# Kernel optimization log

Measured on AMD Instinct MI355X. Metric: run time of the kernel, lower is better.

## Reference

```python
import math
import jax, jax.numpy as jnp
from jax import lax
import numpy as np

D_MODEL = 1024
BATCH = 8
SEQ = 2048
DEPTH = 2

MOBA_HEADS = 8
HEAD_DIM = 64
MOBA_BLOCK = 256
MOBA_TOPK = 3
MOBA_Q_CHUNK = 16
MLA_HEADS = 8
MLA_Q_LORA = 384
MLA_KV_LORA = 256
MLA_NOPE = 64
MLA_ROPE = 32
MLA_V = 64
ROPE_THETA = 10000.0
DIFF_HEADS = 4
DIFF_QK = 64
DIFF_V = 2 * DIFF_QK
PLE_DIM = 256
Q_BLOCK = 128
NORM_EPS = 1e-5
NEG = -1e30

MOBA_W = MOBA_HEADS * HEAD_DIM
MLA_W = MLA_HEADS * MLA_V
DIFF_W = DIFF_HEADS * DIFF_V
DIFF_QK_W = DIFF_HEADS * 2 * DIFF_QK
IN_SIZES = (MOBA_W, MOBA_W, MOBA_W, MOBA_W,
            MLA_Q_LORA, MLA_KV_LORA, MLA_ROPE, MLA_W,
            DIFF_QK_W, DIFF_QK_W, DIFF_W, DIFF_W)
IN_WIDTH = sum(IN_SIZES)
N_BRANCH = 3
ALPHA = (2 * DEPTH) ** 0.25
BETA = (8 * DEPTH) ** -0.25


def _split_points():
    return [int(v) for v in np.cumsum(np.array(IN_SIZES))[:-1]]


def _alibi_slopes():
    n = MOBA_HEADS + DIFF_HEADS
    s = 2.0 ** (-8.0 * (np.arange(n) + 1) / n)
    diff_idx = np.arange(DIFF_HEADS) * (n // DIFF_HEADS)
    moba_idx = np.setdiff1d(np.arange(n), diff_idx)
    return (jnp.asarray(s[moba_idx], dtype=jnp.float32),
            jnp.asarray(s[diff_idx], dtype=jnp.float32))


def _rmsnorm(x, g, eps=1e-6):
    xf = x.astype(jnp.float32)
    y = xf * lax.rsqrt(jnp.mean(xf * xf, axis=-1, keepdims=True) + eps)
    return (y * g.astype(jnp.float32)).astype(x.dtype)


def _layernorm(x, g, b):
    xf = x.astype(jnp.float32)
    mu = jnp.mean(xf, axis=-1, keepdims=True)
    var = jnp.mean(jnp.square(xf - mu), axis=-1, keepdims=True)
    y = (xf - mu) * lax.rsqrt(var + NORM_EPS)
    return (y * g.astype(jnp.float32) + b.astype(jnp.float32)).astype(x.dtype)


def _rope(t, pos):
    d = t.shape[-1]
    freqs = ROPE_THETA ** (-jnp.arange(0, d, 2, dtype=jnp.float32) / d)
    ang = pos.astype(jnp.float32)[:, None] * freqs[None, :]
    cos, sin = jnp.cos(ang), jnp.sin(ang)
    tf = t.astype(jnp.float32)
    t1, t2 = tf[..., : d // 2], tf[..., d // 2:]
    return jnp.concatenate([t1 * cos - t2 * sin, t1 * sin + t2 * cos], axis=-1).astype(t.dtype)


def _split_heads(t, n):
    B, S, _ = t.shape
    return t.reshape(B, S, n, -1).transpose(0, 2, 1, 3)


def _merge_heads(t):
    B, H, S, d = t.shape
    return t.transpose(0, 2, 1, 3).reshape(B, S, H * d)


def moba_attention(q, k, v, slopes):
    B, H, S, dh = q.shape
    blk = MOBA_BLOCK
    nb = -(-S // blk)
    s_pad = nb * blk
    padw = ((0, 0), (0, 0), (0, s_pad - S), (0, 0))
    kp = jnp.pad(k, padw)
    vp = jnp.pad(v, padw)
    kb = kp.reshape(B, H, nb, blk, dh)
    vb = vp.reshape(B, H, nb, blk, dh)
    kmean = jnp.mean(kb.astype(jnp.float32), axis=3)
    pos = jnp.arange(S)
    gate = jnp.einsum('bhsd,bhnd->bhsn', q.astype(jnp.float32), kmean)
    past = jnp.arange(nb)[None, :] < (pos // blk)[:, None]
    gate = jnp.where(past, gate, -jnp.inf)
    kk = min(MOBA_TOPK, nb)
    _, sel = lax.top_k(gate, kk)

    C = MOBA_Q_CHUNK
    nc = S // C
    qc = q.reshape(B, H, nc, C, dh).transpose(2, 0, 1, 3, 4)
    selc = sel.reshape(B, H, nc, C, kk).transpose(2, 0, 1, 3, 4)
    bi = jnp.arange(B)[:, None, None, None]
    hi = jnp.arange(H)[None, :, None, None]
    scale = dh ** -0.5
    offs = jnp.arange(blk)

    def one(args):
        qi, si, c = args
        qpos = c * C + jnp.arange(C)
        ob = (c * C) // blk
        kg = kb[bi, hi, si]
        vg = vb[bi, hi, si]
        s_sel = jnp.einsum('bhqd,bhqjkd->bhqjk', qi, kg).astype(jnp.float32) * scale
        kpos_sel = si[..., None] * blk + offs
        dist_sel = (qpos[None, None, :, None, None] - kpos_sel).astype(jnp.float32)
        s_sel = s_sel - slopes[None, :, None, None, None] * dist_sel
        valid = jnp.arange(kk)[None, :] < (qpos // blk)[:, None]
        s_sel = jnp.where(valid[None, None, :, :, None], s_sel, NEG)
        ko = lax.dynamic_slice_in_dim(kp, ob * blk, blk, axis=2)
        vo = lax.dynamic_slice_in_dim(vp, ob * blk, blk, axis=2)
        dist_own = (qpos[:, None] - (ob * blk + offs)[None, :]).astype(jnp.float32)
        s_own = jnp.einsum('bhqd,bhkd->bhqk', qi, ko).astype(jnp.float32) * scale
        s_own = s_own - slopes[None, :, None, None] * dist_own
        s_own = jnp.where(dist_own >= 0, s_own, NEG)
        s_all = jnp.concatenate([s_sel.reshape(B, H, C, kk * blk), s_own], axis=-1)
        pr = jax.nn.softmax(s_all, axis=-1).astype(v.dtype)
        p_sel = pr[..., : kk * blk].reshape(B, H, C, kk, blk)
        p_own = pr[..., kk * blk:]
        return (jnp.einsum('bhqjk,bhqjkd->bhqd', p_sel, vg)
                + jnp.einsum('bhqk,bhkd->bhqd', p_own, vo))

    out = lax.map(one, (qc, selc, jnp.arange(nc)))
    return out.transpose(1, 2, 0, 3, 4).reshape(B, H, S, dh)


def mla_attention(q, k, v):
    B, H, S, dq = q.shape
    nq = S // Q_BLOCK
    scale = dq ** -0.5
    qb = q.reshape(B, H, nq, Q_BLOCK, dq).transpose(2, 0, 1, 3, 4)
    kpos = jnp.arange(S)

    def one(args):
        qi, i = args
        qpos = i * Q_BLOCK + jnp.arange(Q_BLOCK)
        s = jnp.einsum('bhqd,bhkd->bhqk', qi, k).astype(jnp.float32) * scale
        s = jnp.where(kpos[None, :] <= qpos[:, None], s, NEG)
        pr = jax.nn.softmax(s, axis=-1).astype(v.dtype)
        return jnp.einsum('bhqk,bhkd->bhqd', pr, v)

    out = lax.map(one, (qb, jnp.arange(nq)))
    return out.transpose(1, 2, 0, 3, 4).reshape(B, H, S, -1)


def diff_attention(q, k, v, slopes, lam):
    B, H, S = q.shape[:3]
    nq = S // Q_BLOCK
    scale = DIFF_QK ** -0.5
    qb = q.reshape(B, H, nq, Q_BLOCK, 2, DIFF_QK).transpose(2, 0, 1, 3, 4, 5)
    kpos = jnp.arange(S)

    def one(args):
        qi, i = args
        qpos = i * Q_BLOCK + jnp.arange(Q_BLOCK)
        dist = (qpos[:, None] - kpos[None, :]).astype(jnp.float32)
        s = jnp.einsum('bhqcd,bhkcd->bhcqk', qi, k).astype(jnp.float32) * scale
        s = s - slopes[None, :, None, None, None] * dist
        s = jnp.where(dist >= 0, s, NEG)
        pr = jax.nn.softmax(s, axis=-1)
        a = (pr[:, :, 0] - lam * pr[:, :, 1]).astype(v.dtype)
        return jnp.einsum('bhqk,bhkd->bhqd', a, v)

    out = lax.map(one, (qb, jnp.arange(nq)))
    return out.transpose(1, 2, 0, 3, 4).reshape(B, H, S, -1)


def _layer(x, p_i, li, w_in, gq, gkv, w_uq, w_ukv, lam_p, subln_g, w_a, w_b, w_c,
           w_m, b_m, w_o, ln_g, ln_b, w_pg, w_p, slopes_a, slopes_c):
    B, S, D = x.shape
    pos = jnp.arange(S)
    h = x @ w_in
    (a_q, a_k, a_v, a_z, b_cq, b_ckv, b_kr, b_z,
     c_q, c_k, c_v, c_z) = jnp.split(h, _split_points(), axis=-1)

    ya = moba_attention(_split_heads(a_q, MOBA_HEADS), _split_heads(a_k, MOBA_HEADS),
                        _split_heads(a_v, MOBA_HEADS), slopes_a)
    ya = _merge_heads(ya) * jax.nn.silu(a_z)

    cq = _rmsnorm(b_cq, gq)
    ckv = _rmsnorm(b_ckv, gkv)
    qh = _split_heads(cq @ w_uq, MLA_HEADS)
    q_b = jnp.concatenate([qh[..., :MLA_NOPE], _rope(qh[..., MLA_NOPE:], pos)], axis=-1)
    kvh = _split_heads(ckv @ w_ukv, MLA_HEADS)
    k_rope = _rope(b_kr[:, None], pos)
    k_b = jnp.concatenate([kvh[..., :MLA_NOPE],
                           jnp.broadcast_to(k_rope, (B, MLA_HEADS, S, MLA_ROPE))], axis=-1)
    yb = mla_attention(q_b, k_b, kvh[..., MLA_NOPE:])
    yb = _merge_heads(yb) * jax.nn.silu(b_z)

    lam_init = 0.8 - 0.6 * math.exp(-0.3 * li)
    lf = lam_p.astype(jnp.float32)
    lam = (jnp.exp(jnp.sum(lf[0] * lf[1])) - jnp.exp(jnp.sum(lf[2] * lf[3])) + lam_init)
    qc = c_q.reshape(B, S, DIFF_HEADS, 2, DIFF_QK).transpose(0, 2, 1, 3, 4)
    kc = c_k.reshape(B, S, DIFF_HEADS, 2, DIFF_QK).transpose(0, 2, 1, 3, 4)
    yc = diff_attention(qc, kc, _split_heads(c_v, DIFF_HEADS), slopes_c, lam)
    yc = _rmsnorm(yc, subln_g, eps=1e-5) * (1.0 - lam_init)
    yc = _merge_heads(yc) * jax.nn.silu(c_z)

    g = jax.nn.sigmoid(x @ w_m + b_m)
    ga, gb, gc = jnp.split(g, N_BRANCH, axis=-1)
    merged = ga * (ya @ w_a) + gb * (yb @ w_b) + gc * (yc @ w_c)
    out = merged @ w_o

    r = ALPHA * x + out
    r = r + jax.nn.sigmoid(r @ w_pg) * (p_i @ w_p)
    return _layernorm(r, ln_g, ln_b)


def setup_inputs(seed: int = 0) -> dict:
    key = jax.random.key(seed)
    ks = jax.random.split(key, 20)
    f32 = jnp.float32

    def nrm(k, shape, scale):
        return jax.random.normal(k, shape, f32) * scale

    L, D = DEPTH, D_MODEL
    return {
        'x': nrm(ks[0], (BATCH, SEQ, D), 1.0),
        'p': nrm(ks[1], (L, BATCH, SEQ, PLE_DIM), 1.0),
        'w_in': nrm(ks[2], (L, D, IN_WIDTH), D ** -0.5),
        'mla_q_norm_g': 1.0 + nrm(ks[3], (L, MLA_Q_LORA), 0.01),
        'mla_kv_norm_g': 1.0 + nrm(ks[4], (L, MLA_KV_LORA), 0.01),
        'mla_w_uq': nrm(ks[5], (L, MLA_Q_LORA, MLA_HEADS * (MLA_NOPE + MLA_ROPE)), MLA_Q_LORA ** -0.5),
        'mla_w_ukv': nrm(ks[6], (L, MLA_KV_LORA, MLA_HEADS * (MLA_NOPE + MLA_V)), MLA_KV_LORA ** -0.5),
        'diff_lambda': nrm(ks[7], (L, 4, DIFF_QK), 0.1),
        'diff_subln_g': 1.0 + nrm(ks[8], (L, DIFF_V), 0.01),
        'w_branch_a': nrm(ks[9], (L, MOBA_W, D), BETA * MOBA_W ** -0.5),
        'w_branch_b': nrm(ks[10], (L, MLA_W, D), BETA * MLA_W ** -0.5),
        'w_branch_c': nrm(ks[11], (L, DIFF_W, D), BETA * DIFF_W ** -0.5),
        'w_merge': nrm(ks[12], (L, D, N_BRANCH * D), D ** -0.5),
        'b_merge': nrm(ks[13], (L, N_BRANCH * D), 0.01),
        'w_out': nrm(ks[14], (L, D, D), BETA * D ** -0.5),
        'ln_g': 1.0 + nrm(ks[15], (L, D), 0.01),
        'ln_b': nrm(ks[16], (L, D), 0.01),
        'w_ple_gate': nrm(ks[17], (L, D, D), D ** -0.5),
        'w_ple': nrm(ks[18], (L, PLE_DIM, D), BETA * PLE_DIM ** -0.5),
    }


def reference(x, p, w_in, mla_q_norm_g, mla_kv_norm_g, mla_w_uq, mla_w_ukv, diff_lambda,
              diff_subln_g, w_branch_a, w_branch_b, w_branch_c, w_merge, b_merge, w_out,
              ln_g, ln_b, w_ple_gate, w_ple):
    slopes_a, slopes_c = _alibi_slopes()
    h = x
    for i in range(DEPTH):
        h = _layer(h, p[i], i, w_in[i], mla_q_norm_g[i], mla_kv_norm_g[i], mla_w_uq[i],
                   mla_w_ukv[i], diff_lambda[i], diff_subln_g[i], w_branch_a[i], w_branch_b[i],
                   w_branch_c[i], w_merge[i], b_merge[i], w_out[i], ln_g[i], ln_b[i],
                   w_ple_gate[i], w_ple[i], slopes_a, slopes_c)
    return h
```

## Files before the change

kernel.hip:

```cpp
#include <hip/hip_runtime.h>
#include <hip/hip_cooperative_groups.h>
#include <cstdio>
#include <cstdint>
namespace cg = cooperative_groups;
#ifndef REP_ATT
#define REP_ATT 1
#endif
#ifndef REP_P1
#define REP_P1 1
#endif
#ifndef REP_P0
#define REP_P0 1
#endif

#define LAS __attribute__((address_space(3)))
#define DI __device__ __forceinline__
typedef unsigned short bf16_t;
typedef short bf16x8 __attribute__((ext_vector_type(8)));
typedef short s16x4 __attribute__((ext_vector_type(4)));
typedef float f32x2 __attribute__((ext_vector_type(2)));
typedef float f32x4 __attribute__((ext_vector_type(4)));
typedef float f32x16 __attribute__((ext_vector_type(16)));
typedef unsigned u32x4 __attribute__((ext_vector_type(4)));
typedef unsigned u32x2 __attribute__((ext_vector_type(2)));
typedef __bf16 bf16x2_t __attribute__((ext_vector_type(2)));

constexpr int M = 16384, D = 1024, SEQ = 2048, HM = 8192;
constexpr int HP = 2304;
constexpr int NH1 = 5376;
constexpr int NWIN = 8448;
constexpr float LOG2E = 1.4426950408889634f;
constexpr float QS64 = 0.125f * LOG2E;
constexpr float QS96 = 0.10206207261596575f * LOG2E;
constexpr float ALPHA = 1.4142135623730951f;
constexpr int C_AZ = 0, C_BZ = 512, C_CZ = 1024, C_CKV = 1536, C_CQL = 1792;
constexpr size_t HM_AQ = (size_t)18 * 1048576, HM_AK = (size_t)22 * 1048576, HM_AV = (size_t)26 * 1048576, HM_CQ = (size_t)30 * 1048576, HM_CK = (size_t)34 * 1048576, HM_CV = (size_t)38 * 1048576;

constexpr size_t MiB = 1048576;
constexpr size_t WS_CTL = 0, WS_XB = 2 * MiB, WS_WT = 34 * MiB, WS_PB = 60 * MiB, WS_Y = 68 * MiB, WS_H = 116 * MiB, WS_MLA = 200 * MiB, WS_END = 232 * MiB;
constexpr size_t CTL_BAR = 16384, CTL_LAM = 4096, CTL_ROPE = 65536, CTL_KMP = 384 * 1024, CTL_STQ = 640 * 1024, CTL_STKV = 1152 * 1024;
constexpr size_t OFF_WIN = 0, OFF_WUQ = 8650752, OFF_WUKV = 8945664, OFF_WABC = 9207808, OFF_WO = 10780672, OFF_WPG = 11829248, OFF_WP = 12877824;
constexpr int LDS_BYTES = 132 * 1024, LDS_IDX = 131072;

DI int opaque_s(int v) { asm volatile("" : "+s"(v)); return v; }
DI int opaque_tid() { int t = threadIdx.x; asm volatile("" : "+v"(t)); return t; }
DI unsigned pk2(float lo, float hi) { f32x2 v = {lo, hi}; bf16x2_t b = __builtin_convertvector(v, bf16x2_t); return __builtin_bit_cast(unsigned, b); }
DI float bflo(unsigned w) { return __uint_as_float(w << 16); }
DI float bfhi(unsigned w) { return __uint_as_float(w & 0xffff0000u); }
DI float bf2f(bf16_t b) { return __uint_as_float((unsigned)b << 16); }
DI bf16_t f2bf(float f) { return (bf16_t)(pk2(f, 0.f) & 0xffffu); }
DI float sigm(float x) { return __builtin_amdgcn_rcpf(1.f + __builtin_amdgcn_exp2f(-x * LOG2E)); }
DI float silu(float x) { return x * sigm(x); }
DI u32x4 pack8(const f32x4 a, const f32x4 b) { u32x4 w; w.x = pk2(a[0], a[1]); w.y = pk2(a[2], a[3]); w.z = pk2(b[0], b[1]); w.w = pk2(b[2], b[3]); return w; }
DI void unpack8(const u32x4 w, f32x4& a, f32x4& b) { a = (f32x4){bflo(w.x), bfhi(w.x), bflo(w.y), bfhi(w.y)}; b = (f32x4){bflo(w.z), bfhi(w.z), bflo(w.w), bfhi(w.w)}; }

namespace pg8 {
constexpr int BM = 256, BK = 64, HALF = 128, HTB = HALF * BK * 2, NXCD = 8, WGM = 8;
__host__ __device__ __forceinline__ int lds_byte(int r, int c) { const int st = (r >> 4) * 2 + (c >> 5), rr = r & 15, cc = c & 31, ob = rr * 64 + cc * 2; return st * 1024 + (ob ^ (((ob >> 9) & 1) << 5)); }
__host__ __device__ __forceinline__ void stage_rc(int b, int& R, int& C) { const int st = b / 1024, sb = b % 1024, swz = sb ^ (((sb >> 9) & 1) << 5); R = (st >> 1) * 16 + swz / 64; C = (st & 1) * 32 + (swz % 64) / 2; }
__host__ __device__ __forceinline__ int perm32(int rho) { const int n = rho >> 4, i = rho & 15; return 8 * (i >> 2) + 4 * n + (i & 3); }

struct Unit { int pm, pn; };
struct Gemm { const bf16_t* A; const bf16_t* Bt; int lda, K; };

struct StaticOrder {
    int nM, nN, nwg, G, c;
    DI void init(int M_, int N_, int G_, int c_) { nM = M_ / BM; nN = N_ / BM; nwg = nM * nN; G = G_; c = c_; }
    DI bool next(int i, Unit& u) const {
        const long L = (long)i * G + c; if (L >= nwg) return false;
        int wgid = (int)L; { const int q = nwg / NXCD, r = nwg % NXCD, xcd = wgid % NXCD, off = wgid / NXCD; wgid = (xcd < r ? xcd * (q + 1) : r * (q + 1) + (xcd - r) * q) + off; }
        const int nig = WGM * nN, gid = wgid / nig, fm = gid * WGM, gsz = (nM - fm) < WGM ? (nM - fm) : WGM;
        u.pm = fm + ((wgid % nig) % gsz); u.pn = (wgid % nig) / gsz; return true;
    }
};
struct ListOrder {
    int lo, hi, nN, c, G;
    DI bool next(int i, Unit& u) const {
        int k0 = 0; if (c < lo) k0 = (lo - c + G - 1) / G;
        const int idx = c + (k0 + i) * G; if (idx >= hi) return false;
        const int loc = idx - lo; u.pm = loc / nN; u.pn = loc % nN; return true;
    }
};
struct MergeOrder {
    int c, G;
    DI bool next(int i, Unit& u) const {
        const int tile = c + (i / 3) * G, br = i % 3; if (tile >= 256) return false;
        u.pm = br * 64 + (tile >> 2); u.pn = br * 4 + (tile & 3); return true;
    }
};

template <class Epi, class Sched>
DI void gemm_phase(LAS unsigned char* lds, const Gemm g, const Sched& S, const Epi& E) {
    const int tid = opaque_tid(), wid = __builtin_amdgcn_readfirstlane(tid >> 6), lane = tid & 63, wr = wid >> 2, wc = wid & 3, fr = lane & 15, fq = lane >> 4;
    const int K = g.K, nt = K / BK, lda = g.lda;
    unsigned voffA[2], voffB[2];
#pragma unroll
    for (int i = 0; i < 2; ++i) { int R, C; stage_rc(tid * 16 + i * 8192, R, C); const int Rb = (R & ~31) + perm32(R & 31);
        voffA[i] = (unsigned)(R * lda + C) * 2u; voffB[i] = (unsigned)(Rb * K + C) * 2u; }
    const size_t kstep = (size_t)(BK * 2);
    const size_t hstepA = (size_t)HALF * lda * 2, hstepB = (size_t)HALF * K * 2;
    const size_t tstepA = 2 * hstepA, tstepB = 2 * hstepB;
    const unsigned ldsw = (unsigned)wid * 1024u;
    const int aoff = lds_byte(wr * 64 + fr, fq * 8), boff = lds_byte(wc * 32 + fr, fq * 8);
#define PG8_SA(b, h) (((b) * 2 + (h)) * HTB)
#define PG8_SB(b, h) ((4 + (b) * 2 + (h)) * HTB)
#define PG8_STAGE(bufoff, gbase, voff) do { _Pragma("unroll") for (int _i = 0; _i < 2; ++_i) \
        __builtin_amdgcn_global_load_lds((const unsigned*)((const char*)(gbase) + (voff)[_i]), (LAS unsigned*)(lds + (bufoff) + ldsw + _i * 8192), 16, 0, 0); } while (0)
#define PG8_LDA(dst, b, h) do { _Pragma("unroll") for (int m = 0; m < 4; ++m) _Pragma("unroll") for (int k = 0; k < 2; ++k) dst[m][k] = *(const LAS bf16x8*)(lds + PG8_SA(b, h) + aoff + m * 2048 + k * 1024); } while (0)
#define PG8_LDB(dst, b, h) do { _Pragma("unroll") for (int n = 0; n < 2; ++n) _Pragma("unroll") for (int k = 0; k < 2; ++k) dst[n][k] = *(const LAS bf16x8*)(lds + PG8_SB(b, h) + boff + n * 2048 + k * 1024); } while (0)
#define PG8_MMA(ai, bj, At, Bt) do { __builtin_amdgcn_s_setprio(1); _Pragma("unroll") for (int m = 0; m < 4; ++m) _Pragma("unroll") for (int n = 0; n < 2; ++n) _Pragma("unroll") for (int k = 0; k < 2; ++k) \
        acc[ai][bj][m][n] = __builtin_amdgcn_mfma_f32_16x16x32_bf16(Bt[n][k], At[m][k], acc[ai][bj][m][n], 0, 0, 0); __builtin_amdgcn_s_setprio(0); } while (0)
#define PG8_WAIT_V(n) asm volatile("s_waitcnt vmcnt(" #n ")" ::: "memory")
#define PG8_WAIT_L(n) asm volatile("s_waitcnt lgkmcnt(" #n ")" ::: "memory")
#define PG8_BAR __builtin_amdgcn_s_barrier()
#define PG8_SCHED __builtin_amdgcn_sched_barrier(0)
    Unit cur, nxt; int ui = 0;
    if (!S.next(0, cur)) return;
    f32x4 acc[2][2][4][2];
#pragma unroll
    for (int a = 0; a < 2; ++a)
#pragma unroll
        for (int b = 0; b < 2; ++b)
#pragma unroll
            for (int m = 0; m < 4; ++m)
#pragma unroll
                for (int n = 0; n < 2; ++n) acc[a][b][m][n] = (f32x4){0.f, 0.f, 0.f, 0.f};
    bf16x8 At[4][2], B0[2][2], B1[2][2];
    const char* cA = (const char*)g.A + (size_t)cur.pm * tstepA; const char* cB = (const char*)g.Bt + (size_t)cur.pn * tstepB;
    PG8_STAGE(PG8_SB(0, 0), cB, voffB); PG8_STAGE(PG8_SB(0, 1), cB + hstepB, voffB); PG8_STAGE(PG8_SA(0, 0), cA, voffA); PG8_STAGE(PG8_SA(0, 1), cA + hstepA, voffA);
    if (wr == 1) PG8_BAR;
    PG8_WAIT_V(2); PG8_BAR;
    PG8_STAGE(PG8_SB(1, 0), cB + kstep, voffB); PG8_STAGE(PG8_SA(1, 0), cA + kstep, voffA); PG8_STAGE(PG8_SB(1, 1), cB + hstepB + kstep, voffB);
    PG8_WAIT_V(6); PG8_BAR;
    for (;;) {
        const bool has_next = S.next(ui + 1, nxt);
        const char* nA = has_next ? (const char*)g.A + (size_t)nxt.pm * tstepA : cA; const char* nB = has_next ? (const char*)g.Bt + (size_t)nxt.pn * tstepB : cB;
#pragma nounroll
        for (int t = 0; t < nt; t += 2) {
            const bool last = (t == nt - 2);
            const char* a1 = cA + (size_t)(t + 1) * kstep;
            const char* a2 = last ? nA : cA + (size_t)(t + 2) * kstep; const char* b2 = last ? nB : cB + (size_t)(t + 2) * kstep;
            const char* a3 = a2 + kstep; const char* b3 = b2 + kstep;
            PG8_LDB(B0, 0, 0); PG8_LDB(B1, 0, 1); PG8_SCHED; PG8_LDA(At, 0, 0); PG8_STAGE(PG8_SA(1, 1), a1 + hstepA, voffA);
            PG8_WAIT_V(8); PG8_WAIT_L(0); PG8_BAR; PG8_MMA(0, 0, At, B0); PG8_MMA(0, 1, At, B1); PG8_BAR; PG8_SCHED;
            PG8_LDA(At, 0, 1); PG8_STAGE(PG8_SB(0, 0), b2, voffB); PG8_STAGE(PG8_SB(0, 1), b2 + hstepB, voffB); PG8_STAGE(PG8_SA(0, 0), a2, voffA);
            PG8_WAIT_V(8); PG8_WAIT_L(0); PG8_BAR; PG8_MMA(1, 0, At, B0); PG8_MMA(1, 1, At, B1); PG8_BAR; PG8_SCHED;
            PG8_LDB(B0, 1, 0); PG8_LDB(B1, 1, 1); PG8_SCHED; PG8_LDA(At, 1, 0); PG8_STAGE(PG8_SA(0, 1), a2 + hstepA, voffA);
            PG8_WAIT_V(8); PG8_WAIT_L(0); PG8_BAR; PG8_MMA(0, 0, At, B0); PG8_MMA(0, 1, At, B1); PG8_BAR; PG8_SCHED;
            PG8_LDA(At, 1, 1); PG8_STAGE(PG8_SB(1, 0), b3, voffB); PG8_STAGE(PG8_SB(1, 1), b3 + hstepB, voffB); PG8_STAGE(PG8_SA(1, 0), a3, voffA);
            PG8_WAIT_V(8); PG8_WAIT_L(0); PG8_BAR; PG8_MMA(1, 0, At, B0); PG8_MMA(1, 1, At, B1); PG8_BAR; PG8_SCHED;
        }
        if (wr == 0) PG8_BAR;
        E(acc, cur, wr, wc, fr, fq);
        if (!has_next) break;
#pragma unroll
        for (int a = 0; a < 2; ++a)
#pragma unroll
            for (int b = 0; b < 2; ++b)
#pragma unroll
                for (int m = 0; m < 4; ++m)
#pragma unroll
                    for (int n = 0; n < 2; ++n) acc[a][b][m][n] = (f32x4){0.f, 0.f, 0.f, 0.f};
        cur = nxt; cA = nA; cB = nB; ++ui;
        if (wr == 1) PG8_BAR;
    }
    PG8_WAIT_V(0);
    PG8_BAR;
#undef PG8_SA
#undef PG8_SB
#undef PG8_STAGE
#undef PG8_LDA
#undef PG8_LDB
#undef PG8_MMA
#undef PG8_WAIT_V
#undef PG8_WAIT_L
#undef PG8_BAR
#undef PG8_SCHED
}
typedef f32x4 Acc[2][2][4][2];

struct EpiH {
    bf16_t* H; bf16_t* KB; float* KMP; float* STQ; float* STKV; const float* rope;
    DI void operator()(const Acc& acc, const Unit& u, int wr, int wc, int fr, int fq) const {
        const int row0 = u.pm * BM + wr * 64 + fr;
        {
            const int pn = u.pn; bf16_t* base; int hw = 0, cseg;
            if (pn < 6) { base = H + (pn < 2 ? HM_AQ : pn < 4 ? HM_AK : HM_AV); hw = 64; cseg = (pn & 1) * 256; }
            else if (pn < 10) { base = H + (pn < 8 ? C_AZ : C_BZ); cseg = (pn & 1) * 256; }
            else if (pn < 16) { base = H + (pn < 12 ? HM_CQ : pn < 14 ? HM_CK : HM_CV); hw = 128; cseg = (pn & 1) * 256; }
            else if (pn < 18) { base = H + C_CZ; cseg = (pn & 1) * 256; }
            else { base = H + C_CKV; cseg = (pn - 18) * 256; }
            const int bl = u.pm >> 3, s0 = (u.pm & 7) * 256 + wr * 64 + fr;
#pragma unroll
            for (int bj = 0; bj < 2; ++bj) { const int cs = cseg + bj * HALF + wc * 32 + 8 * fq;
                bf16_t* colp; size_t pitch;
                if (hw == 64) { colp = base + ((size_t)(bl * 8 + (cs >> 6)) * SEQ) * 64 + (cs & 63); pitch = 64; }
                else if (hw == 128) { colp = base + ((size_t)(bl * 4 + (cs >> 7)) * SEQ) * 128 + (cs & 127); pitch = 128; }
                else { colp = base + (size_t)bl * SEQ * HP + cs; pitch = HP; }
#pragma unroll
                for (int ai = 0; ai < 2; ++ai)
#pragma unroll
                    for (int m = 0; m < 4; ++m) *(u32x4*)(colp + (size_t)(s0 + ai * HALF + m * 16) * pitch) = pack8(acc[ai][bj][m][0], acc[ai][bj][m][1]); }
        }
        if (u.pn == 2 || u.pn == 3) {
            float* dst = KMP + (size_t)(u.pm * 2 + wr) * 512 + (u.pn - 2) * 256 + wc * 32 + 8 * fq;
#pragma unroll
            for (int bj = 0; bj < 2; ++bj)
#pragma unroll
                for (int n = 0; n < 2; ++n) { f32x4 s = (f32x4){0.f, 0.f, 0.f, 0.f};
#pragma unroll
                    for (int ai = 0; ai < 2; ++ai)
#pragma unroll
                        for (int m = 0; m < 4; ++m) s += acc[ai][bj][m][n];
#pragma unroll
                    for (int e = 0; e < 4; ++e) { float v = s[e]; v += __shfl_xor(v, 1); v += __shfl_xor(v, 2); v += __shfl_xor(v, 4); v += __shfl_xor(v, 8); s[e] = v; }
                    if (fr == 0) *(f32x4*)(dst + bj * HALF + 4 * n) = s; }
        }
        if (u.pn >= 18) {
#pragma unroll
            for (int ai = 0; ai < 2; ++ai)
#pragma unroll
                for (int m = 0; m < 4; ++m) { const int row = row0 + ai * HALF + m * 16; float ss = 0.f;
#pragma unroll
                    for (int bj = 0; bj < 2; ++bj) { if (u.pn == 20 && bj == 1) continue;
#pragma unroll
                        for (int n = 0; n < 2; ++n) { const f32x4 x = acc[ai][bj][m][n]; ss += (x[0] * x[0] + x[1] * x[1]) + (x[2] * x[2] + x[3] * x[3]); } }
                    ss += __shfl_xor(ss, 16); ss += __shfl_xor(ss, 32);
                    if (fq == 0) { if (u.pn == 18) STKV[(size_t)row * 4 + wc] = ss; else STQ[(size_t)row * 8 + (u.pn - 19) * 4 + wc] = ss; }
                    if (u.pn == 20 && wc == 0) {
                        const int pos = row & (SEQ - 1); f32x4 o[2];
#pragma unroll
                        for (int n = 0; n < 2; ++n) { const f32x4 cs = *(const f32x4*)(rope + ((size_t)pos * 16 + 4 * fq + 2 * n) * 2); const f32x4 t = acc[ai][1][m][n];
                            o[n] = (f32x4){t[0] * cs[0] - t[1] * cs[1], t[0] * cs[1] + t[1] * cs[0], t[2] * cs[2] - t[3] * cs[3], t[2] * cs[3] + t[3] * cs[2]}; }
                        const u32x4 w = pack8(o[0], o[1]);
#pragma unroll
                        for (int h = 0; h < 8; ++h) *(u32x4*)(KB + ((size_t)((row >> 11) * 8 + h) * SEQ + pos) * 96 + 64 + 8 * fq) = w;
                    }
                }
        }
    }
};
template <int MODE> struct EpiUp {
    bf16_t* QB; bf16_t* KB; bf16_t* VB; const float* ST; const float* rope;
    DI void operator()(const Acc& acc, const Unit& u, int wr, int wc, int fr, int fq) const {
        const int row0 = u.pm * BM + wr * 64 + fr;
#pragma unroll
        for (int ai = 0; ai < 2; ++ai)
#pragma unroll
            for (int m = 0; m < 4; ++m) { const int row = row0 + ai * HALF + m * 16; float sc;
                if (MODE == 0) { const f32x4 a = *(const f32x4*)(ST + (size_t)row * 8), b = *(const f32x4*)(ST + (size_t)row * 8 + 4);
                    sc = __builtin_amdgcn_rsqf(((a[0] + a[1]) + (a[2] + a[3]) + (b[0] + b[1]) + (b[2] + b[3])) * (1.f / 384.f) + 1e-6f) * QS96; }
                else { const f32x4 a = *(const f32x4*)(ST + (size_t)row * 4); sc = __builtin_amdgcn_rsqf(((a[0] + a[1]) + (a[2] + a[3])) * (1.f / 256.f) + 1e-6f); }
                const int pos = row & (SEQ - 1);
#pragma unroll
                for (int bj = 0; bj < 2; ++bj) { const int c0 = u.pn * BM + bj * HALF + wc * 32 + 8 * fq;
                    f32x4 v0 = acc[ai][bj][m][0] * sc, v1 = acc[ai][bj][m][1] * sc;
                    if (MODE == 0) { const int j = c0 % 96;
                        if (j >= 64) { const int i0 = (j - 64) >> 1; const f32x4 ca = *(const f32x4*)(rope + ((size_t)pos * 16 + i0) * 2), cb = *(const f32x4*)(rope + ((size_t)pos * 16 + i0 + 2) * 2);
                            v0 = (f32x4){v0[0] * ca[0] - v0[1] * ca[1], v0[0] * ca[1] + v0[1] * ca[0], v0[2] * ca[2] - v0[3] * ca[3], v0[2] * ca[3] + v0[3] * ca[2]};
                            v1 = (f32x4){v1[0] * cb[0] - v1[1] * cb[1], v1[0] * cb[1] + v1[1] * cb[0], v1[2] * cb[2] - v1[3] * cb[3], v1[2] * cb[3] + v1[3] * cb[2]}; }
                        *(u32x4*)(QB + ((size_t)((row >> 11) * 8 + c0 / 96) * SEQ + pos) * 96 + j) = pack8(v0, v1); }
                    else { if (c0 < 512) *(u32x4*)(KB + ((size_t)((row >> 11) * 8 + (c0 >> 6)) * SEQ + pos) * 96 + (c0 & 63)) = pack8(v0, v1);
                           else *(u32x4*)(VB + ((size_t)((row >> 11) * 8 + ((c0 - 512) >> 6)) * SEQ + pos) * 64 + (c0 & 63)) = pack8(v0, v1); }
                }
            }
    }
};
struct EpiG {
    bf16_t* G; const float* bias;
    DI void operator()(const Acc& acc, const Unit& u, int wr, int wc, int fr, int fq) const {
        const int row0 = u.pm * BM + wr * 64 + fr, col0 = u.pn * BM + wc * 32 + 8 * fq;
        f32x4 bv[2][2];
#pragma unroll
        for (int bj = 0; bj < 2; ++bj)
#pragma unroll
            for (int n = 0; n < 2; ++n) bv[bj][n] = *(const f32x4*)(bias + col0 + bj * HALF + 4 * n);
#pragma unroll
        for (int ai = 0; ai < 2; ++ai)
#pragma unroll
            for (int m = 0; m < 4; ++m) { bf16_t* rowp = G + (size_t)(row0 + ai * HALF + m * 16) * 3072 + col0;
#pragma unroll
                for (int bj = 0; bj < 2; ++bj) { f32x4 v0 = acc[ai][bj][m][0] + bv[bj][0], v1 = acc[ai][bj][m][1] + bv[bj][1];
#pragma unroll
                    for (int e = 0; e < 4; ++e) { v0[e] = sigm(v0[e]); v1[e] = sigm(v1[e]); }
                    *(u32x4*)(rowp + bj * HALF) = pack8(v0, v1); } }
    }
};
struct EpiMerge {
    const bf16_t* G; bf16_t* MG;
    DI void operator()(const Acc& acc, const Unit& u, int wr, int wc, int fr, int fq) const {
        const int br = u.pn >> 2, pm = u.pm - 64 * br, pn = u.pn & 3;
        const int row0 = pm * BM + wr * 64 + fr, col0 = pn * BM + wc * 32 + 8 * fq;
#pragma unroll
        for (int ai = 0; ai < 2; ++ai)
#pragma unroll
            for (int m = 0; m < 4; ++m) { const size_t row = (size_t)(row0 + ai * HALF + m * 16);
#pragma unroll
                for (int bj = 0; bj < 2; ++bj) { f32x4 g0, g1; unpack8(*(const u32x4*)(G + row * 3072 + br * 1024 + col0 + bj * HALF), g0, g1);
                    f32x4 v0 = acc[ai][bj][m][0] * g0, v1 = acc[ai][bj][m][1] * g1;
                    bf16_t* dst = MG + row * 1024 + col0 + bj * HALF;
                    if (br > 0) { f32x4 p0, p1; unpack8(*(const u32x4*)dst, p0, p1); v0 += p0; v1 += p1; }
                    *(u32x4*)dst = pack8(v0, v1); } }
    }
};
struct EpiR {
    const float* X; float* R; bf16_t* RB;
    DI void operator()(const Acc& acc, const Unit& u, int wr, int wc, int fr, int fq) const {
        const int row0 = u.pm * BM + wr * 64 + fr, col0 = u.pn * BM + wc * 32 + 8 * fq;
#pragma unroll
        for (int ai = 0; ai < 2; ++ai)
#pragma unroll
            for (int m = 0; m < 4; ++m) { const size_t off = (size_t)(row0 + ai * HALF + m * 16) * 1024 + col0;
#pragma unroll
                for (int bj = 0; bj < 2; ++bj) { const f32x4 x0 = *(const f32x4*)(X + off + bj * HALF), x1 = *(const f32x4*)(X + off + bj * HALF + 4);
                    const f32x4 v0 = x0 * ALPHA + acc[ai][bj][m][0], v1 = x1 * ALPHA + acc[ai][bj][m][1];
                    *(f32x4*)(R + off + bj * HALF) = v0; *(f32x4*)(R + off + bj * HALF + 4) = v1;
                    *(u32x4*)(RB + off + bj * HALF) = pack8(v0, v1); } }
    }
};
struct EpiBf {
    bf16_t* O;
// ... 325 lines not shown
}
typedef const __attribute__((address_space(4))) Params* KParams0;
DI void convert_weights(KParams0 Pk, int l, bf16_t* WT, LAS float* scr) {
    const int tid = opaque_tid();
    constexpr int T0 = 42 * 16, T1 = T0 + 24 * 16, T2 = T1 + 6 * 6, T3 = T2 + 8 * 4, T4 = T3 + 8 * 8, T5 = T4 + 8 * 8, T6 = T5 + 8 * 8, T7 = T6 + 8 * 16, T8 = T7 + 8 * 16, T9 = T8 + 8 * 4;
    for (int t = blockIdx.x; t < T9; t += gridDim.x) {
        const float* src; int srcN, K, kind, loc; bf16_t* dst; const float* ks = nullptr;
        if (t < T0) { src = Pk->in[2] + (size_t)l * 1024 * 5280; srcN = 5280; K = 1024; kind = 0; loc = t; dst = WT + OFF_WIN; }
        else if (t < T1) { src = Pk->in[12] + (size_t)l * 1024 * 3072; srcN = 3072; K = 1024; kind = 1; loc = t - T0; dst = WT + OFF_WIN + (size_t)5376 * 1024; }
        else if (t < T2) { src = Pk->in[5] + (size_t)l * 384 * 768; srcN = 768; K = 384; kind = 2; loc = t - T1; dst = WT + OFF_WUQ; ks = Pk->in[3] + l * 384; }
        else if (t < T3) { src = Pk->in[6] + (size_t)l * 256 * 1024; srcN = 1024; K = 256; kind = 3; loc = t - T2; dst = WT + OFF_WUKV; ks = Pk->in[4] + l * 256; }
        else if (t < T4) { src = Pk->in[9] + (size_t)l * 512 * 1024; srcN = 1024; K = 512; kind = 1; loc = t - T3; dst = WT + OFF_WABC; }
        else if (t < T5) { src = Pk->in[10] + (size_t)l * 512 * 1024; srcN = 1024; K = 512; kind = 1; loc = t - T4; dst = WT + OFF_WABC + (size_t)1024 * 512; }
        else if (t < T6) { src = Pk->in[11] + (size_t)l * 512 * 1024; srcN = 1024; K = 512; kind = 1; loc = t - T5; dst = WT + OFF_WABC + (size_t)2048 * 512; }
        else if (t < T7) { src = Pk->in[14] + (size_t)l * 1024 * 1024; srcN = 1024; K = 1024; kind = 1; loc = t - T6; dst = WT + OFF_WO; }
        else if (t < T8) { src = Pk->in[17] + (size_t)l * 1024 * 1024; srcN = 1024; K = 1024; kind = 1; loc = t - T7; dst = WT + OFF_WPG; }
        else { src = Pk->in[18] + (size_t)l * 256 * 1024; srcN = 1024; K = 256; kind = 1; loc = t - T8; dst = WT + OFF_WP; }
        const int kt = K / 64; const int n0 = (loc / kt) * 128, k0 = (loc % kt) * 64;
        tr_tile(src, srcN, K, dst, kind, n0, k0, ks, scr, tid);
    }
}
DI void convert_rows(const float* src, bf16_t* dst, size_t n) {
    const size_t stride = (size_t)gridDim.x * blockDim.x, ng = n / 8;
    for (size_t i = (size_t)blockIdx.x * blockDim.x + opaque_tid(); i < ng; i += 4 * stride) {
        f32x4 a[4], b[4];
#pragma unroll
        for (int j = 0; j < 4; ++j) { const size_t q = i + j * stride; if (q < ng) { a[j] = *(const f32x4*)(src + q * 8); b[j] = *(const f32x4*)(src + q * 8 + 4); } }
#pragma unroll
        for (int j = 0; j < 4; ++j) { const size_t q = i + j * stride; if (q < ng) *(u32x4*)(dst + q * 8) = pack8(a[j], b[j]); }
    }
}
typedef const __attribute__((address_space(4))) Params* KParams;
DI KParams kparams() { KParams p = (KParams)__builtin_amdgcn_kernarg_segment_ptr(); asm volatile("" : "+s"(p)); return p; }
DI unsigned char* wsbase() { unsigned char* w = kparams()->ws; asm volatile("" : "+s"(w)); return w; }

__global__ void __launch_bounds__(512, 2) fwd_megakernel(Params Punused) {
    extern __shared__ __attribute__((aligned(16))) unsigned char lds_raw[];
    cg::grid_group grid = cg::this_grid();
    LAS unsigned char* lds = (LAS unsigned char*)lds_raw;
#define G opaque_s((int)gridDim.x)
#define cu opaque_s((int)blockIdx.x)
#define XB_  ((bf16_t*)(ws + WS_XB))
#define WT_  ((bf16_t*)(ws + WS_WT))
#define PB_  ((bf16_t*)(ws + WS_PB))
#define Y_   ((bf16_t*)(ws + WS_Y))
#define H_   ((bf16_t*)(ws + WS_H))
#define QB_  ((bf16_t*)(ws + WS_MLA))
#define KB_  (QB_ + (size_t)HM * 768)
#define VB_  (KB_ + (size_t)HM * 768)
#define R_   ((float*)(ws + WS_H))
#define ROPE_ ((float*)(ws + CTL_ROPE))
#define KMP_ ((float*)(ws + CTL_KMP))
#define STQ_ ((float*)(ws + CTL_STQ))
#define STKV_ ((float*)(ws + CTL_STKV))

    if (threadIdx.x < 2) ((volatile LAS unsigned*)(lds + LDS_IDX + 64))[threadIdx.x] = 0u;
    {
        const int tid = opaque_tid();
        KParams P = kparams(); unsigned char* ws = P->ws;
        for (int rep = 0; rep < REP_P0; ++rep) {
        convert_weights(P, 0, WT_, (LAS float*)lds);
        convert_rows(P->in[0], XB_, (size_t)M * D);
        convert_rows(P->in[1], PB_, (size_t)M * 256); }
        float* rope = ROPE_;
        for (int i = cu * 512 + tid; i < SEQ * 16; i += G * 512) {
            const int pos = i >> 4, k = i & 15;
            const float freq = __builtin_amdgcn_exp2f(-(float)k * (13.287712379549449f / 16.f));
            const float ang = (float)pos * freq;
            double rev = (double)ang * 0.15915494309189535; rev -= __builtin_rint(rev);
            const float fr = (float)rev;
            rope[2 * i] = __builtin_amdgcn_cosf(fr); rope[2 * i + 1] = __builtin_amdgcn_sinf(fr);
        }
        if (cu == 0) {
            unsigned* ctl = (unsigned*)(ws + WS_CTL); float* lamv = (float*)(ws + CTL_LAM);
            if (tid < 64) {
#pragma unroll
                for (int l = 0; l < 2; ++l) { const float* dl = P->in[7] + l * 256; float a = dl[tid] * dl[64 + tid], b = dl[128 + tid] * dl[192 + tid];
#pragma unroll
                    for (int s = 1; s < 64; s <<= 1) { a += __shfl_xor(a, s); b += __shfl_xor(b, s); }
                    const float li = (l == 0) ? 0.2f : 0.35550906759096924f;
                    if (tid == 0) lamv[l] = __builtin_amdgcn_exp2f(a * LOG2E) - __builtin_amdgcn_exp2f(b * LOG2E) + li; }
            }
            if (tid < 16) ctl[tid] = 0u;
            { unsigned* bw = (unsigned*)(ws + CTL_BAR); for (int i = tid; i < XCD_BAR_WORDS; i += 512) bw[i] = 0u; }
        }
    }
    grid.sync();
    if (threadIdx.x == 0) { unsigned char* ws = wsbase(); (void)xb_add(&((unsigned*)(ws + CTL_BAR))[XB_XCNT(xb_xcc_id())], 1u); }
#define GSYNC() do { unsigned char* _w = wsbase(); xcd_barrier((unsigned*)(_w + CTL_BAR), (volatile LAS unsigned*)(lds + LDS_IDX + 64)); } while (0)

    for (int l = 0; l < 2; ++l) {
        for (int hf = 0; hf < 2; ++hf) {
            for (int rep = 0; rep < REP_P1; ++rep)
            { unsigned char* ws = wsbase();
              pg8::Gemm g{XB_ + (size_t)hf * HM * D, WT_ + OFF_WIN, D, D}; pg8::StaticOrder S; S.init(HM, NH1, G, cu);
              pg8::EpiH E{H_, KB_, KMP_ + (size_t)hf * 32 * 2 * 512, STQ_ + (size_t)hf * HM * 8, STKV_ + (size_t)hf * HM * 4, ROPE_};
              pg8::gemm_phase(lds, g, S, E); }
            GSYNC();
            { unsigned char* ws = wsbase();
              pg8::Gemm g{H_ + C_CQL, WT_ + OFF_WUQ, HP, 384}; pg8::ListOrder S{0, 96, 3, cu, G};
              pg8::EpiUp<0> E{QB_, KB_, VB_, STQ_ + (size_t)hf * HM * 8, ROPE_}; pg8::gemm_phase(lds, g, S, E); }
            { unsigned char* ws = wsbase();
              pg8::Gemm g{H_ + C_CKV, WT_ + OFF_WUKV, HP, 256}; pg8::ListOrder S{96, 224, 4, cu, G};
              pg8::EpiUp<1> E{QB_, KB_, VB_, STKV_ + (size_t)hf * HM * 4, ROPE_}; pg8::gemm_phase(lds, g, S, E); }
            GSYNC();
            {
                for (int rep = 0; rep < REP_ATT; ++rep)
                for (int vcu = cu; vcu < 256; vcu += G)
                for (int step = 0; step < 4; ++step) {
                    KParams P = kparams(); unsigned char* ws = P->ws;
                    const int x = vcu & 7, sl_ = vcu >> 3;
                    int type, u, bh;
                    if (sl_ < 16) { if (step >= 3) break;
                        if (step < 2) { type = 2; bh = 2 * x + (sl_ >> 3); const int j = sl_ & 7; u = (step == 0) ? 15 - j : j; }
                        else { type = 1; bh = 4 * x + (sl_ >> 2); u = sl_ & 3; } }
                    else { if (step >= 3) break; const int t = sl_ - 16, j = t & 3; bh = 4 * x + (t >> 2);
                        type = (step < 2) ? 0 : 1; u = (step == 1) ? j : 7 - j; }
                    if (type == 0) {
                        const int bl = bh >> 3, h = bh & 7, bg = 4 * hf + bl; const size_t ho = (size_t)bh * SEQ * 64;
                        const float sl = __builtin_amdgcn_exp2f(-(2.f / 3.f) * (float)(h + (h >> 1) + 2)) * LOG2E;
                        attn_unit<64, 64, 64, 256, true, true, true, 4>((LAS char*)lds, H_ + HM_AQ + ho, 64, H_ + HM_AK + ho, 64, H_ + HM_AV + ho, 64,
                            H_ + (size_t)bl * SEQ * HP + C_AZ + h * 64, HP,
                            Y_ + (size_t)bg * SEQ * 512 + h * 64, 512, u * 256, sl, KMP_ + (size_t)bg * 8 * 2 * 512 + h * 64, 0.f, nullptr, 1.f);
                    } else if (type == 1) {
                        const int bl = bh >> 3, h = bh & 7, bg = 4 * hf + bl;
                        attn_unit<96, 96, 64, 256, false, false, true, 2>((LAS char*)lds, QB_ + (size_t)bh * SEQ * 96, 96, KB_ + (size_t)bh * SEQ * 96, 96,
                            VB_ + (size_t)bh * SEQ * 64, 64, H_ + (size_t)bl * SEQ * HP + C_BZ + h * 64, HP,
                            Y_ + (size_t)M * 512 + (size_t)bg * SEQ * 512 + h * 64, 512, u * 256, 0.f, nullptr, 0.f, nullptr, 1.f);
                    } else {
                        const int bl = bh >> 2, h = bh & 3, bg = 4 * hf + bl; const size_t ho = (size_t)bh * SEQ * 128;
                        const float sl = __builtin_amdgcn_exp2f(-(2.f / 3.f) * (float)(3 * h + 1)) * LOG2E;
                        const float lam = ((const float*)(ws + CTL_LAM))[l];
                        const float post = (l == 0) ? 0.8f : (1.f - 0.35550906759096924f);
                        attn_unit<64, 128, 128, 128, true, false, false, 1>((LAS char*)lds, H_ + HM_CQ + ho, 128, H_ + HM_CK + ho, 128, H_ + HM_CV + ho, 128,
                            H_ + (size_t)bl * SEQ * HP + C_CZ + h * 128, HP,
                            Y_ + (size_t)2 * M * 512 + (size_t)bg * SEQ * 512 + h * 128, 512, u * 128, sl, nullptr, lam, P->in[8] + l * 128, post);
                    }
                }
            }
            GSYNC();
        }
        { KParams P = kparams(); unsigned char* ws = P->ws;
          pg8::Gemm g{XB_, WT_ + OFF_WIN + (size_t)5376 * 1024, D, D}; pg8::StaticOrder S; S.init(M, 3072, G, cu);
          pg8::EpiG E{H_, P->in[13] + l * 3072}; pg8::gemm_phase(lds, g, S, E); }
        GSYNC();
        { unsigned char* ws = wsbase();
          pg8::Gemm g{Y_, WT_ + OFF_WABC, 512, 512}; pg8::MergeOrder S{cu, G};
          pg8::EpiMerge E{H_, XB_}; pg8::gemm_phase(lds, g, S, E); }
        GSYNC();
        { KParams P = kparams(); unsigned char* ws = P->ws;
          pg8::Gemm g{XB_, WT_ + OFF_WO, D, D}; pg8::StaticOrder S; S.init(M, D, G, cu);
          pg8::EpiR E{(l == 0) ? P->in[0] : (const float*)P->out, R_, Y_}; pg8::gemm_phase(lds, g, S, E); }
        GSYNC();
        { unsigned char* ws = wsbase();
          pg8::Gemm g{PB_, WT_ + OFF_WP, 256, 256}; pg8::StaticOrder S; S.init(M, D, G, cu);
          pg8::EpiBf E{XB_}; pg8::gemm_phase(lds, g, S, E); }
        { unsigned char* ws = wsbase();
          pg8::Gemm g{Y_, WT_ + OFF_WPG, D, D}; pg8::StaticOrder S; S.init(M, D, G, cu);
          pg8::EpiR2 E{R_, XB_}; pg8::gemm_phase(lds, g, S, E); }
        GSYNC();
        {
            KParams P = kparams(); unsigned char* ws = P->ws;
            const int tid = opaque_tid(), lane = tid & 63, wid = tid >> 6;
            const float* lg = P->in[15] + l * 1024; const float* lb = P->in[16] + l * 1024;
            float* outp = P->out; const float* R = R_; bf16_t* XB = XB_;
            const int gstep = (int)gridDim.x * 8;
            for (int row = (int)blockIdx.x * 8 + wid; row < M; row += 2 * gstep) {
                const bool two = row + gstep < M;
                const float* rp0 = R + (size_t)row * 1024; const float* rp1 = R + (size_t)(two ? row + gstep : row) * 1024;
                f32x4 v[2][4]; float s0 = 0.f, s1 = 0.f;
#pragma unroll
                for (int j = 0; j < 4; ++j) { v[0][j] = *(const f32x4*)(rp0 + 4 * lane + 256 * j); v[1][j] = *(const f32x4*)(rp1 + 4 * lane + 256 * j); }
#pragma unroll
                for (int j = 0; j < 4; ++j) { s0 += (v[0][j][0] + v[0][j][1]) + (v[0][j][2] + v[0][j][3]); s1 += (v[1][j][0] + v[1][j][1]) + (v[1][j][2] + v[1][j][3]); }
#pragma unroll
                for (int k = 1; k < 64; k <<= 1) { s0 += __shfl_xor(s0, k); s1 += __shfl_xor(s1, k); }
                const float mu0 = s0 * (1.f / 1024.f), mu1 = s1 * (1.f / 1024.f); float q0 = 0.f, q1 = 0.f;
#pragma unroll
                for (int j = 0; j < 4; ++j) { v[0][j] -= mu0; v[1][j] -= mu1;
                    q0 += (v[0][j][0] * v[0][j][0] + v[0][j][1] * v[0][j][1]) + (v[0][j][2] * v[0][j][2] + v[0][j][3] * v[0][j][3]);
                    q1 += (v[1][j][0] * v[1][j][0] + v[1][j][1] * v[1][j][1]) + (v[1][j][2] * v[1][j][2] + v[1][j][3] * v[1][j][3]); }
#pragma unroll
                for (int k = 1; k < 64; k <<= 1) { q0 += __shfl_xor(q0, k); q1 += __shfl_xor(q1, k); }
                const float rs0 = __builtin_amdgcn_rsqf(q0 * (1.f / 1024.f) + 1e-5f), rs1 = __builtin_amdgcn_rsqf(q1 * (1.f / 1024.f) + 1e-5f);
#pragma unroll
                for (int j = 0; j < 4; ++j) { const f32x4 gv = *(const f32x4*)(lg + 4 * lane + 256 * j), bv = *(const f32x4*)(lb + 4 * lane + 256 * j);
#pragma unroll
// ... 39 lines not shown
```

Measured before the change: 1.836 ms.

## Replace grid barrier before MLA up-projections with per-row-block dependency counters

```diff
diff --git a/kernel.hip b/kernel.hip
--- a/kernel.hip
+++ b/kernel.hip
@@ -38,7 +38,7 @@
 
 constexpr size_t MiB = 1048576;
 constexpr size_t WS_CTL = 0, WS_XB = 2 * MiB, WS_WT = 34 * MiB, WS_PB = 60 * MiB, WS_Y = 68 * MiB, WS_H = 116 * MiB, WS_MLA = 200 * MiB, WS_END = 232 * MiB;
-constexpr size_t CTL_BAR = 16384, CTL_LAM = 4096, CTL_ROPE = 65536, CTL_KMP = 384 * 1024, CTL_STQ = 640 * 1024, CTL_STKV = 1152 * 1024;
+constexpr size_t CTL_DEP = 8192, CTL_BAR = 16384, CTL_LAM = 4096, CTL_ROPE = 65536, CTL_KMP = 384 * 1024, CTL_STQ = 640 * 1024, CTL_STKV = 1152 * 1024;
 constexpr size_t OFF_WIN = 0, OFF_WUQ = 8650752, OFF_WUKV = 8945664, OFF_WABC = 9207808, OFF_WO = 10780672, OFF_WPG = 11829248, OFF_WP = 12877824;
 constexpr int LDS_BYTES = 132 * 1024, LDS_IDX = 131072;
 
@@ -69,6 +69,17 @@
     DI bool next(int i, Unit& u) const {
         const long L = (long)i * G + c; if (L >= nwg) return false;
         int wgid = (int)L; { const int q = nwg / NXCD, r = nwg % NXCD, xcd = wgid % NXCD, off = wgid / NXCD; wgid = (xcd < r ? xcd * (q + 1) : r * (q + 1) + (xcd - r) * q) + off; }
+        const int nig = WGM * nN, gid = wgid / nig, fm = gid * WGM, gsz = (nM - fm) < WGM ? (nM - fm) : WGM;
+        u.pm = fm + ((wgid % nig) % gsz); u.pn = (wgid % nig) / gsz; return true;
+    }
+};
+struct P1Order {
+    int G, c;
+    DI bool next(int i, Unit& u) const {
+        const long L = (long)i * G + c; if (L >= 672) return false;
+        if (L < 96) { u.pm = (int)L / 3; u.pn = 18 + (int)L % 3; return true; }
+        const int nM = 32, nN = 18, nwg = 576;
+        int wgid = (int)L - 96; { const int q = nwg / NXCD, r = nwg % NXCD, xcd = wgid % NXCD, off = wgid / NXCD; wgid = (xcd < r ? xcd * (q + 1) : r * (q + 1) + (xcd - r) * q) + off; }
         const int nig = WGM * nN, gid = wgid / nig, fm = gid * WGM, gsz = (nM - fm) < WGM ? (nM - fm) : WGM;
         u.pm = fm + ((wgid % nig) % gsz); u.pn = (wgid % nig) / gsz; return true;
     }
@@ -180,7 +191,7 @@
 typedef f32x4 Acc[2][2][4][2];
 
 struct EpiH {
-    bf16_t* H; bf16_t* KB; float* KMP; float* STQ; float* STKV; const float* rope;
+    bf16_t* H; bf16_t* KB; float* KMP; float* STQ; float* STKV; const float* rope; unsigned* dep;
     DI void operator()(const Acc& acc, const Unit& u, int wr, int wc, int fr, int fq) const {
         const int row0 = u.pm * BM + wr * 64 + fr;
         {
@@ -237,6 +248,15 @@
                         for (int h = 0; h < 8; ++h) *(u32x4*)(KB + ((size_t)((row >> 11) * 8 + h) * SEQ + pos) * 96 + 64 + 8 * fq) = w;
                     }
                 }
+        }
+        if (u.pn >= 18) {
+            asm volatile("s_waitcnt vmcnt(0)" ::: "memory");
+            __syncthreads();
+            if (threadIdx.x == 0) {
+                __builtin_amdgcn_fence(__ATOMIC_RELEASE, "agent");
+                asm volatile("s_waitcnt vmcnt(0)" ::: "memory");
+                __hip_atomic_fetch_add(dep + u.pm, 8u, __ATOMIC_RELAXED, __HIP_MEMORY_SCOPE_AGENT);
+            }
         }
     }
 };
@@ -728,6 +748,7 @@
                     if (tid == 0) lamv[l] = __builtin_amdgcn_exp2f(a * LOG2E) - __builtin_amdgcn_exp2f(b * LOG2E) + li; }
             }
             if (tid < 16) ctl[tid] = 0u;
+            if (tid < 128) ((unsigned*)(ws + CTL_DEP))[tid] = 0u;
             { unsigned* bw = (unsigned*)(ws + CTL_BAR); for (int i = tid; i < XCD_BAR_WORDS; i += 512) bw[i] = 0u; }
         }
     }
@@ -739,16 +760,30 @@
         for (int hf = 0; hf < 2; ++hf) {
             for (int rep = 0; rep < REP_P1; ++rep)
             { unsigned char* ws = wsbase();
-              pg8::Gemm g{XB_ + (size_t)hf * HM * D, WT_ + OFF_WIN, D, D}; pg8::StaticOrder S; S.init(HM, NH1, G, cu);
-              pg8::EpiH E{H_, KB_, KMP_ + (size_t)hf * 32 * 2 * 512, STQ_ + (size_t)hf * HM * 8, STKV_ + (size_t)hf * HM * 4, ROPE_};
+              pg8::Gemm g{XB_ + (size_t)hf * HM * D, WT_ + OFF_WIN, D, D}; pg8::P1Order S{G, cu};
+              pg8::EpiH E{H_, KB_, KMP_ + (size_t)hf * 32 * 2 * 512, STQ_ + (size_t)hf * HM * 8, STKV_ + (size_t)hf * HM * 4, ROPE_, (unsigned*)(ws + CTL_DEP) + (l * 2 + hf) * 32};
               pg8::gemm_phase(lds, g, S, E); }
-            GSYNC();
-            { unsigned char* ws = wsbase();
-              pg8::Gemm g{H_ + C_CQL, WT_ + OFF_WUQ, HP, 384}; pg8::ListOrder S{0, 96, 3, cu, G};
-              pg8::EpiUp<0> E{QB_, KB_, VB_, STQ_ + (size_t)hf * HM * 8, ROPE_}; pg8::gemm_phase(lds, g, S, E); }
-            { unsigned char* ws = wsbase();
-              pg8::Gemm g{H_ + C_CKV, WT_ + OFF_WUKV, HP, 256}; pg8::ListOrder S{96, 224, 4, cu, G};
-              pg8::EpiUp<1> E{QB_, KB_, VB_, STKV_ + (size_t)hf * HM * 4, ROPE_}; pg8::gemm_phase(lds, g, S, E); }
+            {
+                const int Gn = G, rem = 672 % Gn, NE = Gn - rem, e = cu - rem;
+                pg8::ListOrder Sq{0, (e >= 0) ? 96 : 0, 3, (e >= 0) ? e : 0, NE}, Skv{96, (e >= 0) ? 224 : 96, 4, (e >= 0) ? e : 0, NE};
+                if (opaque_tid() == 0) {
+                    unsigned char* ws = wsbase(); unsigned* dep = (unsigned*)(ws + CTL_DEP) + (l * 2 + hf) * 32; pg8::Unit u;
+                    for (int pass = 0; pass < 2; ++pass)
+                        for (int i = 0; pass == 0 ? Sq.next(i, u) : Skv.next(i, u); ++i) {
+                            unsigned sp = 0;
+                            while (__hip_atomic_load(dep + u.pm, __ATOMIC_RELAXED, __HIP_MEMORY_SCOPE_AGENT) < 24u) { __builtin_amdgcn_s_sleep(2); if (++sp > (1u << 24)) break; }
+                        }
+                    __builtin_amdgcn_fence(__ATOMIC_ACQUIRE, "agent");
+                    asm volatile("s_waitcnt vmcnt(0)" ::: "memory");
+                }
+                __syncthreads();
+                { unsigned char* ws = wsbase();
+                  pg8::Gemm g{H_ + C_CQL, WT_ + OFF_WUQ, HP, 384};
+                  pg8::EpiUp<0> E{QB_, KB_, VB_, STQ_ + (size_t)hf * HM * 8, ROPE_}; pg8::gemm_phase(lds, g, Sq, E); }
+                { unsigned char* ws = wsbase();
+                  pg8::Gemm g{H_ + C_CKV, WT_ + OFF_WUKV, HP, 256};
+                  pg8::EpiUp<1> E{QB_, KB_, VB_, STKV_ + (size_t)hf * HM * 4, ROPE_}; pg8::gemm_phase(lds, g, Skv, E); }
+            }
             GSYNC();
             {
                 for (int rep = 0; rep < REP_ATT; ++rep)
```

New measurement: 1.802 ms. No clear change (-1.9%).
